# Kernel tuning notes

Measured on AMD Instinct MI355X. Metric: run time of the kernel, lower is better.

Reference implementation:

```python
import jax, jax.numpy as jnp
from jax import lax
import numpy as np

D_MODEL = 1024
BATCH = 8
SEQ = 2048
DEPTH = 1
DEC_BATCH = 32
DEC_SEQ = 64
PAST_LEN = 4096

CHUNK = 64
Q_BLOCK = 128
FOX_HEADS = 8
FOX_DIM = 64
MLA_HEADS = 8
MLA_NOPE = 64
MLA_ROPE = 32
MLA_VDIM = 64
Q_LORA = 384
KV_LORA = 256
D_FF = 2816
CONV_W = 3
ROPE_THETA = 10000.0
EPS = 1e-6
NEG = -1e30

FOX_W = FOX_HEADS * FOX_DIM
MLA_W = MLA_HEADS * MLA_VDIM
D_MIX = FOX_W + MLA_W
IN_SIZES = [FOX_W, FOX_W, FOX_W, FOX_HEADS, Q_LORA, KV_LORA, MLA_ROPE]
D_IN = sum(IN_SIZES)
IN_SPLIT_POINTS = [int(s) for s in np.cumsum(IN_SIZES)[:-1]]


def rmsnorm(x, g):
    xf = x.astype(jnp.float32)
    y = xf * lax.rsqrt(jnp.mean(xf * xf, axis=-1, keepdims=True) + EPS)
    return (y * g.astype(jnp.float32)).astype(x.dtype)


def rope(x, pos):
    half = MLA_ROPE // 2
    inv = ROPE_THETA ** (-jnp.arange(half, dtype=jnp.float32) / half)
    ang = pos.astype(jnp.float32)[:, None] * inv[None, :]
    cos = jnp.cos(ang)[:, None, :]
    sin = jnp.sin(ang)[:, None, :]
    xf = x.astype(jnp.float32)
    x1, x2 = xf[..., :half], xf[..., half:]
    return jnp.concatenate([x1 * cos - x2 * sin, x1 * sin + x2 * cos], axis=-1).astype(x.dtype)


def over_query_blocks(attend, q_side, q_pos):
    T = q_pos.shape[0]
    blk = min(Q_BLOCK, T)
    nb = T // blk

    def split(a):
        return jnp.moveaxis(a.reshape(a.shape[0], nb, blk, *a.shape[2:]), 1, 0)

    xs = (tuple(split(a) for a in q_side), q_pos.reshape(nb, blk))
    out = lax.map(lambda b: attend(*b[0], b[1]), xs)
    out = jnp.moveaxis(out, 0, 1)
    return out.reshape(out.shape[0], T, *out.shape[3:])


def fox_attend(q, k, v, fq, fk, q_pos, k_pos):
    s = jnp.einsum('bqhd,bkhd->bhqk', q, k, preferred_element_type=jnp.float32) * (FOX_DIM ** -0.5)
    s = s + jnp.transpose(fq, (0, 2, 1))[:, :, :, None] - jnp.transpose(fk, (0, 2, 1))[:, :, None, :]
    mask = k_pos[None, :] <= q_pos[:, None]
    p = jax.nn.softmax(jnp.where(mask, s, NEG), axis=-1)
    return jnp.einsum('bhqk,bkhd->bqhd', p.astype(v.dtype), v)


def mla_attend(q_lat, q_rope, q_pos, c_kv, k_rope, k_pos, w_uv):
    s = (jnp.einsum('bqhc,bkc->bhqk', q_lat, c_kv, preferred_element_type=jnp.float32)
         + jnp.einsum('bqhr,bkr->bhqk', q_rope, k_rope, preferred_element_type=jnp.float32))
    s = s * ((MLA_NOPE + MLA_ROPE) ** -0.5)
    mask = (k_pos // CHUNK)[None, :] <= (q_pos // CHUNK)[:, None]
    p = jax.nn.softmax(jnp.where(mask, s, NEG), axis=-1)
    o_lat = jnp.einsum('bhqk,bkc->bqhc', p.astype(c_kv.dtype), c_kv)
    return jnp.einsum('bqhc,chd->bqhd', o_lat, w_uv)


def layer(x, past, lp):
    (g_attn, w_in, b_f, g_q, w_q_up, g_kv, w_uk, w_uv, w_out,
     g_ffn, w_up, conv_w, conv_b, w_down) = lp
    pk, pv, plogf, pc, pkr, pconv = past
    B, T, _ = x.shape
    P = pk.shape[1]
    q_pos = P + jnp.arange(T, dtype=jnp.int32)
    k_pos = jnp.arange(P + T, dtype=jnp.int32)

    h = rmsnorm(x, g_attn)
    z = h @ w_in
    q, k, v, f_lin, q_c, c_kv, k_r = jnp.split(z, IN_SPLIT_POINTS, axis=-1)

    q = q.reshape(B, T, FOX_HEADS, FOX_DIM)
    k = k.reshape(B, T, FOX_HEADS, FOX_DIM)
    v = v.reshape(B, T, FOX_HEADS, FOX_DIM)
    logf = jax.nn.log_sigmoid(f_lin.astype(jnp.float32) + b_f.astype(jnp.float32))
    plogf32 = plogf.astype(jnp.float32)
    f_past = jnp.cumsum(plogf32, axis=1)
    f_new = jnp.sum(plogf32, axis=1, keepdims=True) + jnp.cumsum(logf, axis=1)
    f_keys = jnp.concatenate([f_past, f_new], axis=1)
    k_all = jnp.concatenate([pk.astype(k.dtype), k], axis=1)
    v_all = jnp.concatenate([pv.astype(v.dtype), v], axis=1)
    fox = over_query_blocks(
        lambda qb, fb, pb: fox_attend(qb, k_all, v_all, fb, f_keys, pb, k_pos),
        (q, f_new), q_pos)

    q_full = (rmsnorm(q_c, g_q) @ w_q_up).reshape(B, T, MLA_HEADS, MLA_NOPE + MLA_ROPE)
    q_nope = q_full[..., :MLA_NOPE]
    q_rope = rope(q_full[..., MLA_NOPE:], q_pos)
    q_lat = jnp.einsum('bthd,chd->bthc', q_nope, w_uk)
    c_kv = rmsnorm(c_kv, g_kv)
    k_r = rope(k_r[:, :, None, :], q_pos)[:, :, 0, :]
    c_all = jnp.concatenate([pc.astype(c_kv.dtype), c_kv], axis=1)
    kr_all = jnp.concatenate([pkr.astype(k_r.dtype), k_r], axis=1)
    mla = over_query_blocks(
        lambda lb, rb, pb: mla_attend(lb, rb, pb, c_all, kr_all, k_pos, w_uv),
        (q_lat, q_rope), q_pos)

    mixed = jnp.concatenate([fox.reshape(B, T, FOX_W), mla.reshape(B, T, MLA_W)], axis=-1)
    x = x + mixed @ w_out

    u = rmsnorm(x, g_ffn) @ w_up
    up = jnp.concatenate([pconv.astype(u.dtype), u], axis=1)
    uc = conv_b + sum(conv_w[j] * up[:, j:j + T] for j in range(CONV_W))
    gate, val = jnp.split(uc, 2, axis=-1)
    x = x + (jax.nn.silu(gate) * val) @ w_down
    conv_new = up[:, -(CONV_W - 1):]
    return x, (k, v, logf, c_kv, k_r, conv_new)


def setup_inputs(seed: int = 0) -> dict:
    key = jax.random.key(seed)
    ks = jax.random.split(key, 32)
    f32 = jnp.float32
    nrm = lambda k, s: jax.random.normal(k, s, f32)
    return {
        "x_prompt": nrm(ks[0], (BATCH, SEQ, D_MODEL)),
        "x_sample": nrm(ks[1], (DEC_BATCH, DEC_SEQ, D_MODEL)),
        "cache_fox_k": nrm(ks[2], (DEPTH, DEC_BATCH, PAST_LEN, FOX_HEADS, FOX_DIM)),
        "cache_fox_v": nrm(ks[3], (DEPTH, DEC_BATCH, PAST_LEN, FOX_HEADS, FOX_DIM)),
        "cache_fox_logf": jax.nn.log_sigmoid(2.0 + 0.5 * nrm(ks[4], (DEPTH, DEC_BATCH, PAST_LEN, FOX_HEADS))),
        "cache_mla_latent": nrm(ks[5], (DEPTH, DEC_BATCH, PAST_LEN, KV_LORA)),
        "cache_mla_krope": nrm(ks[6], (DEPTH, DEC_BATCH, PAST_LEN, MLA_ROPE)),
        "state_ffn_conv": nrm(ks[7], (DEPTH, DEC_BATCH, CONV_W - 1, 2 * D_FF)),
        "attn_norm": 1.0 + 0.05 * nrm(ks[8], (DEPTH, D_MODEL)),
        "w_in": nrm(ks[9], (DEPTH, D_MODEL, D_IN)) * D_MODEL ** -0.5,
        "b_forget": 2.0 + 0.5 * nrm(ks[10], (DEPTH, FOX_HEADS)),
        "q_norm": 1.0 + 0.05 * nrm(ks[11], (DEPTH, Q_LORA)),
        "w_q_up": nrm(ks[12], (DEPTH, Q_LORA, MLA_HEADS * (MLA_NOPE + MLA_ROPE))) * Q_LORA ** -0.5,
        "kv_norm": 1.0 + 0.05 * nrm(ks[13], (DEPTH, KV_LORA)),
        "w_uk": nrm(ks[14], (DEPTH, KV_LORA, MLA_HEADS, MLA_NOPE)) * KV_LORA ** -0.5,
        "w_uv": nrm(ks[15], (DEPTH, KV_LORA, MLA_HEADS, MLA_VDIM)) * KV_LORA ** -0.5,
        "w_out": nrm(ks[16], (DEPTH, D_MIX, D_MODEL)) * D_MIX ** -0.5,
        "ffn_norm": 1.0 + 0.05 * nrm(ks[17], (DEPTH, D_MODEL)),
        "w_up": nrm(ks[18], (DEPTH, D_MODEL, 2 * D_FF)) * D_MODEL ** -0.5,
        "conv_w": nrm(ks[19], (DEPTH, CONV_W, 2 * D_FF)) * CONV_W ** -0.5,
        "conv_b": 0.01 * nrm(ks[20], (DEPTH, 2 * D_FF)),
        "w_down": nrm(ks[21], (DEPTH, D_FF, D_MODEL)) * D_FF ** -0.5,
        "final_norm": 1.0 + 0.05 * nrm(ks[22], (D_MODEL,)),
    }


def reference(x_prompt, x_sample, cache_fox_k, cache_fox_v, cache_fox_logf, cache_mla_latent,
              cache_mla_krope, state_ffn_conv, attn_norm, w_in, b_forget, q_norm, w_q_up, kv_norm,
              w_uk, w_uv, w_out, ffn_norm, w_up, conv_w, conv_b, w_down, final_norm):
    hp, hs = x_prompt, x_sample
    Bp = x_prompt.shape[0]
    dt = x_prompt.dtype
    new_p, new_s = [], []
    for l in range(DEPTH):
        lp = (attn_norm[l], w_in[l], b_forget[l], q_norm[l], w_q_up[l], kv_norm[l], w_uk[l], w_uv[l],
              w_out[l], ffn_norm[l], w_up[l], conv_w[l], conv_b[l], w_down[l])
        no_past = (jnp.zeros((Bp, 0, FOX_HEADS, FOX_DIM), dt), jnp.zeros((Bp, 0, FOX_HEADS, FOX_DIM), dt),
                   jnp.zeros((Bp, 0, FOX_HEADS), jnp.float32), jnp.zeros((Bp, 0, KV_LORA), dt),
                   jnp.zeros((Bp, 0, MLA_ROPE), dt), jnp.zeros((Bp, CONV_W - 1, 2 * D_FF), dt))
        hp, st_p = layer(hp, no_past, lp)
        past = (cache_fox_k[l], cache_fox_v[l], cache_fox_logf[l], cache_mla_latent[l],
                cache_mla_krope[l], state_ffn_conv[l])
        hs, st_s = layer(hs, past, lp)
        new_p.append(st_p)
        new_s.append(st_s)
    y_prompt = rmsnorm(hp, final_norm)
    y_sample = rmsnorm(hs, final_norm)
    fox_k_p, fox_v_p, fox_logf_p, mla_latent_p, mla_krope_p, ffn_conv_p = [jnp.stack(f) for f in zip(*new_p)]
    fox_k_s, fox_v_s, fox_logf_s, mla_latent_s, mla_krope_s, ffn_conv_s = [jnp.stack(f) for f in zip(*new_s)]
    return (y_prompt, y_sample,
            fox_k_p, fox_v_p, fox_logf_p, mla_latent_p, mla_krope_p, ffn_conv_p,
            fox_k_s, fox_v_s, fox_logf_s, mla_latent_s, mla_krope_s, ffn_conv_s)
```

## Files before the change

kernel.hip:

```cpp
#include <hip/hip_runtime.h>
#include <cstdio>
#include <cstdint>
namespace pg8 {
#define PG8_LAS __attribute__((address_space(3)))
typedef unsigned short bf16_t;
typedef short bf16x8 __attribute__((ext_vector_type(8)));
typedef float f32x4 __attribute__((ext_vector_type(4)));
typedef unsigned u32x4 __attribute__((ext_vector_type(4)));
constexpr int BM = 256, BK = 64, HALF = 128, HTB = HALF * BK * 2  , STAGE_BYTES = 8 * HTB, NXCD = 8, WGM = 8;

__host__ __device__ __forceinline__ int lds_byte(int r, int c) { const int st = (r >> 4) * 2 + (c >> 5), rr = r & 15, cc = c & 31, ob = rr * 64 + cc * 2; return st * 1024 + (ob ^ (((ob >> 9) & 1) << 5)); }
__host__ __device__ __forceinline__ void stage_rc(int b, int& R, int& C) { const int st = b / 1024, sb = b % 1024, swz = sb ^ (((sb >> 9) & 1) << 5); R = (st >> 1) * 16 + swz / 64; C = (st & 1) * 32 + (swz % 64) / 2; }
__host__ __device__ __forceinline__ int perm32(int rho) { const int n = rho >> 4, i = rho & 15; return 8 * (i >> 2) + 4 * n + (i & 3); }

struct Unit { int pm, pn, k0, nkt, sl; };
struct Gemm { const bf16_t* A; const bf16_t* Bt; int M, N, K; };

struct StaticOrder {
    int nM, nN, nwg, G, c, nkt;
    __host__ __device__ void init(int M, int N, int K, int G_, int c_) { nM = M / BM; nN = N / BM; nwg = nM * nN; G = G_; c = c_; nkt = K / BK; }
    __host__ __device__ bool next(int i, Unit& u) const {
        const long L = (long)i * G + c; if (L >= nwg) return false;
        int wgid = (int)L; { const int q = nwg / NXCD, r = nwg % NXCD, xcd = wgid % NXCD, off = wgid / NXCD; wgid = (xcd < r ? xcd * (q + 1) : r * (q + 1) + (xcd - r) * q) + off; }
        const int nig = WGM * nN, gid = wgid / nig, fm = gid * WGM, gsz = (nM - fm) < WGM ? (nM - fm) : WGM;
// ... 208 lines not shown
        sum = 0u; cnt = 0u; mine = 0u;
#pragma unroll
        for (unsigned j = 0; j < 16; ++j) { const unsigned c = xb_ld(&bar[XB_XCNT(j)]); sum += c; cnt += (c > 0u) ? 1u : 0u; mine = (j == x) ? c : mine; }
        if (sum == G) break;
        __builtin_amdgcn_s_sleep(1);
        if ((++sp & 255u) == 0u) { if (xb_ld(&bar[XB_TMO])) break; if (sp > XB_SPIN_CAP) { atomicAdd(&bar[XB_TMO], 1u); break; } }
    }
    nloc = mine > 0u ? mine : 1u; nx = cnt > 0u ? cnt : 1u;
}

__device__ __forceinline__ void xcd_barrier(const XcdBarrier& b) {
    asm volatile("s_waitcnt vmcnt(0)" ::: "memory");
    __syncthreads();
    if (threadIdx.x == 0) {
        unsigned* bar = b.bar;
        __builtin_amdgcn_s_waitcnt(0);
        unsigned nloc = b.st[0], nx = b.st[1];
        if (nloc == 0u) { xcd_barrier_complete(bar, b.x, nloc, nx); b.st[0] = nloc; b.st[1] = nx; }
        const unsigned old = xb_add(&bar[XB_XSUB(b.x)], 1u);
        const unsigned gen = old / nloc;
        if (old + 1u == (gen + 1u) * nloc) {
            __builtin_amdgcn_fence(__ATOMIC_RELEASE, "agent");
            asm volatile("s_waitcnt vmcnt(0)" ::: "memory");
            const unsigned og = xb_add(&bar[XB_TOP], 1u);
            const unsigned tg = og / nx;
            if (og + 1u == (tg + 1u) * nx) xb_add(&bar[XB_TOPGEN], 1u);
            else XB_SPIN(xb_ld(&bar[XB_TOPGEN]) == tg, bar);
            __builtin_amdgcn_fence(__ATOMIC_ACQUIRE, "agent");
            xb_add(&bar[XB_XGEN(b.x)], 1u);
            asm volatile("s_waitcnt vmcnt(0)" ::: "memory");
        } else {
            XB_SPIN(xb_ld(&bar[XB_XGEN(b.x)]) == gen, bar);
            __builtin_amdgcn_fence(__ATOMIC_ACQUIRE, "agent");
            asm volatile("s_waitcnt vmcnt(0)" ::: "memory");
        }
    }
    __syncthreads();
}

template <int MODE> __device__ __forceinline__ int srccol(int n) {
    if (MODE == 0) return n;
    if (MODE == 2) return ((n & 16) ? DFF : 0) + 16 * (n >> 5) + (n & 15);
    if (n < 1536) return n;
    if (n < 1920) return 1544 + (n - 1536);
    if (n < 2176) return 1928 + (n - 1920);
    if (n < 2208) return 2184 + (n - 2176);
    if (n < 2216) return 1536 + (n - 2208);
    return -1;
}
template <int MODE>
__device__ __forceinline__ void tr_item(const float* W, int K, int Nsrc, int Ndst, bf16* WT, int row_off, LAS float* scr, int item, int lane) {
    const int nblk = Ndst / 32, kb = item / nblk, nb = item % nblk, k0 = 64 * kb, n0 = 32 * nb;
    const int sc = srccol<MODE>(n0 + (lane & 31));
#pragma unroll 8
    for (int i = 0; i < 32; ++i) { const int kk = 2 * i + (lane >> 5); scr[kk * 33 + (lane & 31)] = sc >= 0 ? W[(size_t)(k0 + kk) * Nsrc + sc] : 0.f; }
    lds_wait();
    const int c = lane & 7;
#pragma unroll
    for (int j = 0; j < 4; ++j) { const int n = (lane >> 3) + 8 * j; const LAS float* s = scr + (8 * c) * 33 + n;
        u32x4 o; o.x = pk2(s[0 * 33], s[1 * 33]); o.y = pk2(s[2 * 33], s[3 * 33]); o.z = pk2(s[4 * 33], s[5 * 33]); o.w = pk2(s[6 * 33], s[7 * 33]);
        *(u32x4*)(WT + (size_t)(row_off + n0 + n) * K + k0 + 8 * c) = o; }
    lds_wait();
}
template <bool OUTF>
__device__ __forceinline__ void rms_row(const float* xrow, const float* g, void* orow, int lane, const float* slab = nullptr, int nslab = 0, size_t slab_stride = 0) {
    const f32x4* xr = (const f32x4*)xrow + lane; const f32x4* gr = (const f32x4*)g + lane;
    f32x4 v[4]; float s = 0.f;
#pragma unroll
    for (int j = 0; j < 4; ++j) v[j] = xr[64 * j];
    for (int k = 0; k < nslab; ++k) { const f32x4* sr = (const f32x4*)(slab + (size_t)k * slab_stride) + lane;
#pragma unroll
        for (int j = 0; j < 4; ++j) v[j] += sr[64 * j]; }
#pragma unroll
    for (int j = 0; j < 4; ++j) { s += (v[j].x * v[j].x + v[j].y * v[j].y) + (v[j].z * v[j].z + v[j].w * v[j].w); }
    const float rstd = rsqrtf(wave_sum(s) * (1.f / DM) + EPS);
#pragma unroll
    for (int j = 0; j < 4; ++j) { const f32x4 gv = gr[64 * j]; const f32x4 o = v[j] * rstd * gv;
        if (OUTF) ((f32x4*)orow)[64 * j + lane] = o;
        else ((u32x2*)orow)[64 * j + lane] = (u32x2){pk2(o.x, o.y), pk2(o.z, o.w)}; }
}
__device__ __forceinline__ void cvt_stream(const float* src, bf16* dst, size_t n4, size_t gtid, size_t gthreads) {
    size_t i = gtid;
    for (; i + 7 * gthreads < n4; i += 8 * gthreads) {
        f32x4 v[8];
#pragma unroll
        for (int k = 0; k < 8; ++k) v[k] = __builtin_nontemporal_load((const f32x4*)src + i + k * gthreads);
#pragma unroll
        for (int k = 0; k < 8; ++k) ((u32x2*)dst)[i + k * gthreads] = (u32x2){pk2(v[k].x, v[k].y), pk2(v[k].z, v[k].w)};
    }
    for (; i < n4; i += gthreads) { const f32x4 v = ((const f32x4*)src)[i]; ((u32x2*)dst)[i] = (u32x2){pk2(v.x, v.y), pk2(v.z, v.w)}; }
}
__device__ __forceinline__ float wave_incl_scan(float v, int lane) {
#pragma unroll
    for (int o = 1; o < 64; o <<= 1) { const float t = __shfl_up(v, o); if (lane >= o) v += t; }
    return v;
}

template <int NCH>
__device__ __forceinline__ void scan_seq(const float* src, float* dst, float base, int lane, LAS float* scr) {
    float v[NCH];
#pragma unroll
    for (int c = 0; c < NCH; ++c) v[c] = src[(size_t)(64 * c + lane) * 8];
#pragma unroll
    for (int c = 0; c < NCH; ++c) { v[c] = wave_incl_scan(v[c], lane); if (lane == 63) scr[c] = v[c]; }
    lds_wait();
    const float st = wave_incl_scan(lane < NCH ? scr[lane] : 0.f, lane);
    lds_wait();
#pragma unroll
    for (int c = 0; c < NCH; ++c) { const float carry = c ? __builtin_bit_cast(float, __builtin_amdgcn_readlane(__builtin_bit_cast(int, st), c ? c - 1 : 0)) : 0.f; dst[64 * c + lane] = (v[c] + carry + base) * LOG2E; }
}
__device__ __forceinline__ void p0_prologue(const Args& A, LAS unsigned char* lds) {
    const int tid = threadIdx.x, lane = tid & 63, wave = tid >> 6;
    const int G = gridDim.x, gw = blockIdx.x * NWAVES + wave, NGW = G * NWAVES;
    unsigned char* ws = A.ws;
    LAS float* scr = (LAS float*)(lds + wave * 16384);
    constexpr int I_IN = (DM / 64) * (NZ / 32), I_Q = (384 / 64) * (768 / 32), I_UK = (256 / 64) * (512 / 32), I_OUT = (DM / 64) * (DM / 32),
                  I_UP = (DM / 64) * (DFF2 / 32), I_DN = (DFF / 64) * (DM / 32);
    constexpr int NITEMS = I_IN + I_Q + 2 * I_UK + I_OUT + I_UP + I_DN;
    for (int it = gw; it < NITEMS; it += NGW) {
        int r = it;
        if (r < I_IN) { tr_item<1>(A.in[9], DM, DIN, NZ, (bf16*)(ws + WS_WIN), 0, scr, r, lane); continue; } r -= I_IN;
        if (r < I_Q) { tr_item<0>(A.in[12], 384, 768, 768, (bf16*)(ws + WS_WQ), 0, scr, r, lane); continue; } r -= I_Q;
        if (r < I_UK) { tr_item<0>(A.in[14], 256, 512, 512, (bf16*)(ws + WS_WKV), 0, scr, r, lane); continue; } r -= I_UK;
        if (r < I_UK) { tr_item<0>(A.in[15], 256, 512, 512, (bf16*)(ws + WS_WKV), 512, scr, r, lane); continue; } r -= I_UK;
        if (r < I_OUT) { tr_item<0>(A.in[16], DM, DM, DM, (bf16*)(ws + WS_WOUT), 0, scr, r, lane); continue; } r -= I_OUT;
        if (r < I_UP) { tr_item<2>(A.in[18], DM, DFF2, DFF2, (bf16*)(ws + WS_WUP), 0, scr, r, lane); continue; } r -= I_UP;
        tr_item<0>(A.in[21], DFF, DM, DM, (bf16*)(ws + WS_WDOWN), 0, scr, r, lane);
    }
    for (int it = gw; it < 8 * 12 * 8; it += NGW) {
        const int h = it / 96, kt = (it % 96) / 8, ct = it % 8; const int r32 = lane & 31, hi2 = lane >> 5;
        const float* wq = A.in[12] + (size_t)(kt * 32 + r32) * 768 + h * 96 + 8 * hi2; const float* uk = A.in[14] + (size_t)(ct * 32 + r32) * 512 + h * 64 + 8 * hi2;
        f32x16 acc = {};
#pragma unroll
        for (int st = 0; st < 4; ++st) {
            const f32x4 a0 = *(const f32x4*)(wq + 16 * st), a1 = *(const f32x4*)(wq + 16 * st + 4), b0 = *(const f32x4*)(uk + 16 * st), b1 = *(const f32x4*)(uk + 16 * st + 4);
            const u32x4 aw = {pk2(a0.x, a0.y), pk2(a0.z, a0.w), pk2(a1.x, a1.y), pk2(a1.z, a1.w)}, bw = {pk2(b0.x, b0.y), pk2(b0.z, b0.w), pk2(b1.x, b1.y), pk2(b1.z, b1.w)};
            acc = __builtin_amdgcn_mfma_f32_32x32x16_bf16(__builtin_bit_cast(bf16x8, aw), __builtin_bit_cast(bf16x8, bw), acc, 0, 0, 0);
        }
        bf16* o = (bf16*)(ws + WS_WQA) + (size_t)(h * 256 + ct * 32 + r32) * 384 + kt * 32 + 4 * hi2;
#pragma unroll
        for (int q = 0; q < 4; ++q) st_bf4(o + 8 * q, (f32x4){acc[4 * q], acc[4 * q + 1], acc[4 * q + 2], acc[4 * q + 3]});
    }
    for (int m = gw; m < TOK; m += NGW) {
        const float* xr = m < TP ? A.in[0] + (size_t)m * DM : A.in[1] + (size_t)(m - TP) * DM;
        rms_row<false>(xr, A.in[8], (bf16*)(ws + WS_H) + (size_t)m * DM, lane);
    }
    {
        const int gt = blockIdx.x * NTHREADS + tid, GT = G * NTHREADS;
        for (int i = gt; i < 2112 * 16; i += GT) {
            const int pidx = i >> 4, k = i & 15; const int pos = pidx < 2048 ? pidx : PAST + (pidx - 2048);
            const float inv = exp2f(-(float)k * (13.287712379549449f / 16.f));
            const float ang = (float)pos * inv;
            const float kq = floorf(ang * 0.15915494309189535f);
            float r = fmaf(-kq, 6.2831854820251465f, ang); r = fmaf(-kq, -1.7484555e-7f, r);
            const float rev = r * 0.15915494309189535f;
            ((f32x2*)(ws + WS_CS))[i] = (f32x2){__builtin_amdgcn_cosf(rev), __builtin_amdgcn_sinf(rev)};
        }
    }
    for (int sq = (wave == 0 ? (int)blockIdx.x : NBS * 8); sq < NBS * 8; sq += G) {
        const int b = sq >> 3, h = sq & 7; const float* lf = A.in[4] + (size_t)b * PAST * 8 + h; float* Fo = (float*)(ws + WS_FS) + (size_t)sq * KVS;
        scan_seq<PAST / 64>(lf, Fo, 0.f, lane, scr);
    }
    {
        const size_t gt = (size_t)blockIdx.x * NTHREADS + tid, GT = (size_t)G * NTHREADS;
        cvt_stream(A.in[5], (bf16*)(ws + WS_LATPAST), (size_t)NPAST * 256 / 4, gt, GT);
        cvt_stream(A.in[6], (bf16*)(ws + WS_KRPAST), (size_t)NPAST * 32 / 4, gt, GT);
    }
}

__device__ __forceinline__ void rope4(f32x4& x1, f32x4& x2, const float* cs  ) {
    const f32x4 a = ((const f32x4*)cs)[0], b = ((const f32x4*)cs)[1];
    const f32x4 c = {a.x, a.z, b.x, b.z}, s = {a.y, a.w, b.y, b.w};
    const f32x4 o1 = x1 * c - x2 * s, o2 = x1 * s + x2 * c; x1 = o1; x2 = o2;
}
__device__ __forceinline__ float log_sigmoid(float x) { return fminf(x, 0.f) - log1pf(__expf(-fabsf(x))); }

struct EpiZ {
    static constexpr bool PERM = false, AFTER_DRAIN = false;
    bf16 *qfox, *knew, *vnew, *krnew; float* zbuf; float* out; const float* cs; const float* bfg;
    __device__ __forceinline__ void operator()(const f32x4 (&acc)[2][2][4][2], const pg8::Unit& u, int wr, int wc, int fr, int fq) const {
        const bool smp = u.pm >= TP / 256;
        const int row0 = u.pm * 256 + wr * 64 + fr;
#pragma unroll
        for (int bj = 0; bj < 2; ++bj) {
            const int cg = u.pn * 256 + bj * 128 + wc * 32;
            const int c0 = cg + 4 * fq;
#pragma unroll
            for (int ai = 0; ai < 2; ++ai)
#pragma unroll
                for (int m = 0; m < 4; ++m) {
                    const int row = row0 + ai * 128 + m * 16; const size_t lr = smp ? (size_t)(row - TP) : (size_t)row;
                    f32x4 v0 = acc[ai][bj][m][0], v1 = acc[ai][bj][m][1];
                    if (cg < 512) { const float sc = 0.125f * LOG2E; st_bf4(qfox + (size_t)row * 512 + c0, v0 * sc); st_bf4(qfox + (size_t)row * 512 + c0 + 16, v1 * sc); }
                    else if (cg < 1024) { const int c = c0 - 512; float* o = out + (smp ? O_KS : O_KP) + lr * 512 + c; *(f32x4*)o = v0; *(f32x4*)(o + 16) = v1;
                        st_bf4(knew + (size_t)row * 512 + c, v0); st_bf4(knew + (size_t)row * 512 + c + 16, v1); }
                    else if (cg < 1536) { const int c = c0 - 1024; float* o = out + (smp ? O_VS : O_VP) + lr * 512 + c; *(f32x4*)o = v0; *(f32x4*)(o + 16) = v1;
                        st_bf4(vnew + (size_t)row * 512 + c, v0); st_bf4(vnew + (size_t)row * 512 + c + 16, v1); }
                    else if (cg < 2176) { float* z = zbuf + (size_t)row * ZW + (c0 - 1536); *(f32x4*)z = v0; *(f32x4*)(z + 16) = v1; }
                    else if (cg == 2176) {
                        const int pidx = smp ? 2048 + ((row - TP) & 63) : (row & 2047);
                        rope4(v0, v1, cs + ((size_t)pidx * 16 + 4 * fq) * 2);
                        float* o = out + (smp ? O_KRS : O_KRP) + lr * 32 + 4 * fq; *(f32x4*)o = v0; *(f32x4*)(o + 16) = v1;
                        st_bf4(krnew + (size_t)row * 32 + 4 * fq, v0); st_bf4(krnew + (size_t)row * 32 + 4 * fq + 16, v1);
                    } else if (cg == 2208) {
                        if (fq < 2) { const f32x4 b = *(const f32x4*)(bfg + 4 * fq);
                            f32x4 lf; lf.x = log_sigmoid(v0.x + b.x); lf.y = log_sigmoid(v0.y + b.y); lf.z = log_sigmoid(v0.z + b.z); lf.w = log_sigmoid(v0.w + b.w);
                            *(f32x4*)(out + (smp ? O_LFS : O_LFP) + lr * 8 + 4 * fq) = lf; }
                    }
                }
        }
    }
};
struct EpiBf {
    static constexpr bool PERM = true, AFTER_DRAIN = false;
    bf16* O; int ldc; float sc;
    __device__ __forceinline__ void operator()(const f32x4 (&acc)[2][2][4][2], const pg8::Unit& u, int wr, int wc, int fr, int fq) const {
        const int row0 = u.pm * 256 + wr * 64 + fr;
#pragma unroll
        for (int ai = 0; ai < 2; ++ai)
#pragma unroll
            for (int m = 0; m < 4; ++m) { bf16* rp = O + (size_t)(row0 + ai * 128 + m * 16) * ldc + u.pn * 256 + wc * 32 + 8 * fq;
#pragma unroll
                for (int bj = 0; bj < 2; ++bj) { const f32x4 v0 = acc[ai][bj][m][0] * sc, v1 = acc[ai][bj][m][1] * sc;
                    *(u32x4*)(rp + bj * 128) = (u32x4){pk2(v0.x, v0.y), pk2(v0.z, v0.w), pk2(v1.x, v1.y), pk2(v1.z, v1.w)}; } }
    }
};
constexpr int DN_SL = 8;
template <int NKT  >
struct SplitOrder {
    int G, c;
    __device__ __forceinline__ bool next(int i, pg8::Unit& u) const {
        const int L = i * G + c; if (L >= 256 + 32 * DN_SL) return false;
        const bool full = L < 256; const int r = full ? L : L - 256, x = r & 7, y = r >> 3;
        pg8::Unit t; t.pm = full ? 8 * x + (y & 7) : 64 + x; t.pn = full ? (y >> 3) : (y & 3); const int sl = y >> 2;
        if (NKT == 44) { t.k0 = full ? 0 : (sl < 6 ? 6 * sl : 36 + 4 * (sl - 6)); t.nkt = full ? 44 : (sl < 6 ? 6 : 4); }
        else { t.k0 = full ? 0 : 2 * sl; t.nkt = full ? 16 : 2; }
        t.sl = full ? -1 : sl;
        u = t; return true;
    }
    __device__ __forceinline__ void a_ready(const pg8::Unit&) const {}
    __device__ __forceinline__ void done(const pg8::Unit&) const {}
};
typedef SplitOrder<44> DownOrder;
struct EpiDown {
    static constexpr bool PERM = false, AFTER_DRAIN = false;
    const float* x1; float* x2; float* slab;
    __device__ __forceinline__ void operator()(const f32x4 (&acc)[2][2][4][2], const pg8::Unit& u, int wr, int wc, int fr, int fq) const {
        const int row0 = u.pm * 256 + wr * 64 + fr; const bool part = u.sl >= 0;
#pragma unroll
        for (int ai = 0; ai < 2; ++ai)
#pragma unroll
            for (int m = 0; m < 4; ++m) { const int row = row0 + ai * 128 + m * 16; const int cb = u.pn * 256 + wc * 32 + 4 * fq;
                if (part) { float* op = slab + ((size_t)u.sl * TS + (row - TP)) * DM + cb;
#pragma unroll
                    for (int bj = 0; bj < 2; ++bj)
#pragma unroll
                        for (int n = 0; n < 2; ++n) *(f32x4*)(op + bj * 128 + n * 16) = acc[ai][bj][m][n]; }
                else { const float* bp = x1 + (size_t)row * DM + cb; float* op = x2 + (size_t)row * DM + cb;
#pragma unroll
                    for (int bj = 0; bj < 2; ++bj)
#pragma unroll
                        for (int n = 0; n < 2; ++n) *(f32x4*)(op + bj * 128 + n * 16) = *(const f32x4*)(bp + bj * 128 + n * 16) + acc[ai][bj][m][n]; } }
    }
};
struct EpiOut {
    static constexpr bool PERM = false, AFTER_DRAIN = false;
    const float* b0; const float* b1; float* O; bf16* H; const float* g; float* rowss; float* slab;
    __device__ __forceinline__ void operator()(const f32x4 (&acc)[2][2][4][2], const pg8::Unit& u, int wr, int wc, int fr, int fq) const {
        const int row0 = u.pm * 256 + wr * 64 + fr; const bool smp = u.pm >= TP / 256; const int cb = u.pn * 256 + wc * 32 + 4 * fq;
        if (u.sl >= 0) {
#pragma unroll
            for (int ai = 0; ai < 2; ++ai)
#pragma unroll
                for (int m = 0; m < 4; ++m) { float* sp = slab + ((size_t)u.sl * TS + (row0 + ai * 128 + m * 16 - TP)) * DM + cb;
#pragma unroll
                    for (int bj = 0; bj < 2; ++bj)
#pragma unroll
                        for (int n = 0; n < 2; ++n) *(f32x4*)(sp + bj * 128 + n * 16) = acc[ai][bj][m][n]; }
            return;
        }
        f32x4 gv[2][2];
#pragma unroll
        for (int bj = 0; bj < 2; ++bj)
#pragma unroll
            for (int n = 0; n < 2; ++n) gv[bj][n] = *(const f32x4*)(g + cb + bj * 128 + n * 16);
#pragma unroll
        for (int ai = 0; ai < 2; ++ai)
#pragma unroll
            for (int m = 0; m < 4; ++m) { const int row = row0 + ai * 128 + m * 16;
                const float* bp = (smp ? b1 + (size_t)(row - TP) * DM : b0 + (size_t)row * DM) + cb; float* op = O + (size_t)row * DM + cb; bf16* hp = H + (size_t)row * DM + cb;
                float ss = 0.f;
#pragma unroll
                for (int bj = 0; bj < 2; ++bj)
#pragma unroll
                    for (int n = 0; n < 2; ++n) { const f32x4 x = *(const f32x4*)(bp + bj * 128 + n * 16) + acc[ai][bj][m][n]; *(f32x4*)(op + bj * 128 + n * 16) = x;
                        ss += (x.x * x.x + x.y * x.y) + (x.z * x.z + x.w * x.w); st_bf4(hp + bj * 128 + n * 16, x * gv[bj][n]); }
                ss += __shfl_xor(ss, 16); ss += __shfl_xor(ss, 32);
                if (fq == 0) rowss[(size_t)row * 16 + u.pn * 4 + wc] = ss;
            }
    }
};
struct EpiRes {
    static constexpr bool PERM = false, AFTER_DRAIN = false;
    const float* b0; const float* b1; float* O;
    __device__ __forceinline__ void operator()(const f32x4 (&acc)[2][2][4][2], const pg8::Unit& u, int wr, int wc, int fr, int fq) const {
        const int row0 = u.pm * 256 + wr * 64 + fr; const bool smp = u.pm >= TP / 256;
#pragma unroll
        for (int ai = 0; ai < 2; ++ai)
#pragma unroll
            for (int m = 0; m < 4; ++m) { const int row = row0 + ai * 128 + m * 16; const int cb = u.pn * 256 + wc * 32 + 4 * fq;
                const float* bp = (smp ? b1 + (size_t)(row - TP) * DM : b0 + (size_t)row * DM) + cb; float* op = O + (size_t)row * DM + cb;
#pragma unroll
                for (int bj = 0; bj < 2; ++bj)
#pragma unroll
                    for (int n = 0; n < 2; ++n) *(f32x4*)(op + bj * 128 + n * 16) = *(const f32x4*)(bp + bj * 128 + n * 16) + acc[ai][bj][m][n]; }
    }
};


__device__ __forceinline__ float silu(float g) { return g * __builtin_amdgcn_rcpf(1.f + fast_exp2(-g * LOG2E)); }
template <int CTRL> __device__ __forceinline__ float dpp_mov(float old, float src) {
    return __builtin_bit_cast(float, __builtin_amdgcn_update_dpp(__builtin_bit_cast(int, old), __builtin_bit_cast(int, src), CTRL, 0xf, 0xf, false)); }
__device__ __forceinline__ f32x4 rows_m1(f32x4 cur, f32x4 prev) { f32x4 o;
#pragma unroll
    for (int e = 0; e < 4; ++e) o[e] = dpp_mov<0x111>(dpp_mov<0x121>(0.f, prev[e]), cur[e]);
    return o; }
__device__ __forceinline__ f32x4 rows_m2(f32x4 cur, f32x4 prev) { f32x4 o;
#pragma unroll
    for (int e = 0; e < 4; ++e) o[e] = dpp_mov<0x112>(dpp_mov<0x122>(0.f, prev[e]), cur[e]);
    return o; }
struct EpiGlu {
    static constexpr bool PERM = false, AFTER_DRAIN = false;
    bf16* act; float* edge; const float* cw; const float* cb; const float* rowss;
    __device__ __forceinline__ void operator()(const f32x4 (&acc)[2][2][4][2], const pg8::Unit& u, int wr, int wc, int fr, int fq) const {
        float rstd[2][4];
#pragma unroll
        for (int ai = 0; ai < 2; ++ai)
#pragma unroll
            for (int m = 0; m < 4; ++m) rstd[ai][m] = rowss[u.pm * 256 + ai * 128 + wr * 64 + m * 16 + fr];
#pragma unroll
        for (int bj = 0; bj < 2; ++bj) {
            const int j = 16 * ((u.pn * 256 + bj * 128 + wc * 32) >> 5) + 4 * fq;
            const f32x4 w0g = *(const f32x4*)(cw + j), w1g = *(const f32x4*)(cw + DFF2 + j), w2g = *(const f32x4*)(cw + 2 * DFF2 + j), bg = *(const f32x4*)(cb + j);
            const f32x4 w0v = *(const f32x4*)(cw + DFF + j), w1v = *(const f32x4*)(cw + DFF2 + DFF + j), w2v = *(const f32x4*)(cw + 2 * DFF2 + DFF + j), bv = *(const f32x4*)(cb + DFF + j);
#pragma unroll
            for (int ai = 0; ai < 2; ++ai) {
                const int blk = u.pm * 4 + ai * 2 + wr; const int row0 = blk * 64 + fr;
#pragma unroll
                for (int m = 0; m < 4; ++m) {
                    const f32x4 gc = acc[ai][bj][m][0] * rstd[ai][m], vc = acc[ai][bj][m][1] * rstd[ai][m];
                    const f32x4 gp = acc[ai][bj][m ? m - 1 : 0][0] * rstd[ai][m ? m - 1 : 0], vp = acc[ai][bj][m ? m - 1 : 0][1] * rstd[ai][m ? m - 1 : 0];
                    const f32x4 g1 = rows_m1(gc, gp), g2 = rows_m2(gc, gp), v1 = rows_m1(vc, vp), v2 = rows_m2(vc, vp);
// ... 92 lines not shown
struct AttnArgs {
    const bf16* Q; int qstride;
    const void *Ka_past, *Ka_new; int kastride;
    const bf16 *Kb_past, *Kb_new; int kbstride;
    const void *V_past, *V_new; int vstride;
    const float *Fq, *Fk;
    bf16* O; int ostride;
    int P, qpos0, nkv;
    const float* cs;
};
__device__ __forceinline__ int crow(int r, int hi) { return (r & 3) + 8 * (r >> 2) + 4 * hi; }
__device__ __forceinline__ s16x4 tr_read(const LAS unsigned char* p) { typedef short v4i16 __attribute__((ext_vector_type(4))); return __builtin_bit_cast(s16x4, __builtin_amdgcn_ds_read_tr16_b64_v4i16((LAS v4i16*)p)); }

template <int DQK, bool FOX, int QS, int KS, bool F32>
__device__ __forceinline__ void attn_unit(const AttnArgs& a, LAS unsigned char* lds_base) {
    LAS unsigned char* const lds = lds_base;
    static_assert(QS * KS == NWAVES, "8 waves");
    constexpr int KRB = (DQK + 8) * 2, VRB = 144, NKK = DQK / 16;
    constexpr int OFF_V = 64 * KS * KRB, OFF_F = OFF_V + 64 * KS * VRB, OFF_Q = OFF_F + 64 * KS * 4, OFF_END = OFF_Q + QS * NKK * 1024;
    constexpr bool QLDS = KS > 1;
    static_assert(OFF_END <= 131072, "attention LDS");
    int tid = threadIdx.x; asm volatile("" : "+v"(tid));
    const int lane = tid & 63, q32 = lane & 31, hi = lane >> 5; const int wid = __builtin_amdgcn_readfirstlane(tid >> 6);
    const int qs = wid % QS, ks = wid / QS;
    const int NT = (a.nkv + 64 * KS - 1) / (64 * KS);
    const int qmin = a.qpos0 + qs * 32, qpos = qmin + q32;
    bf16x8 qf[NKK];
    { const bf16* qp = a.Q + (size_t)(qs * 32 + q32) * a.qstride + hi * 8;
#pragma unroll
      for (int kk = 0; kk < NKK; ++kk) qf[kk] = *(const bf16x8*)(qp + kk * 16); }
    if (DQK == 96) {
        const int pidx = qpos < SEQ ? qpos : SEQ + (qpos - PAST);
        const f32x4* cp = (const f32x4*)(a.cs + ((size_t)pidx * 16 + 8 * hi) * 2);
        const u32x4 w1 = __builtin_bit_cast(u32x4, qf[NKK - 2]), w2 = __builtin_bit_cast(u32x4, qf[NKK - 1]); u32x4 r1, r2;
#pragma unroll
        for (int j = 0; j < 4; ++j) { const f32x4 c = cp[j];
            const float a0 = bflo(w1[j]), a1 = bfhi(w1[j]), b0 = bflo(w2[j]), b1 = bfhi(w2[j]);
            r1[j] = pk2(a0 * c.x - b0 * c.y, a1 * c.z - b1 * c.w); r2[j] = pk2(a0 * c.y + b0 * c.x, a1 * c.w + b1 * c.z); }
        qf[NKK - 2] = __builtin_bit_cast(bf16x8, r1); qf[NKK - 1] = __builtin_bit_cast(bf16x8, r2);
    }
    LAS unsigned char* qlds = lds + OFF_Q + qs * (NKK * 1024) + lane * 16;
    if (QLDS) {
#pragma unroll
        for (int kk = 0; kk < NKK; ++kk) *(LAS bf16x8*)(qlds + kk * 1024) = qf[kk];
    }
    const float fqv = FOX ? a.Fq[qs * 32 + q32] : 0.f;
    float mrun = -1e30f, lsum = 0.f; f32x16 o0 = {}, o1 = {};
    u32x4 rka[KS], rv[F32 ? 1 : KS]; u32x4 rkb[(DQK == 96) ? (KS + 1) / 2 : 1]; float rf = 0.f;
    f32x4 fka[F32 ? KS : 1][2], fva[F32 ? KS : 1][2];
    const int lrow = tid >> 3, lch = tid & 7;
    const int brow = (tid & 255) >> 2, bch = tid & 3;
    auto load_k = [&](int T) {
        const int jT = T * KS * 64; const bool past = jT < a.P; const size_t r0 = (size_t)(past ? jT : jT - a.P);
        if (F32) { const float* kp = (const float*)(past ? a.Ka_past : a.Ka_new) + (r0 + lrow) * a.kastride + lch * 8;
#pragma unroll
            for (int s = 0; s < KS; ++s) if (jT + s * 64 < a.nkv) { const f32x4* p4 = (const f32x4*)(kp + (size_t)s * 64 * a.kastride); fka[F32 ? s : 0][0] = p4[0]; fka[F32 ? s : 0][1] = p4[1]; } }
        else { const bf16* kp = (const bf16*)(past ? a.Ka_past : a.Ka_new) + (r0 + lrow) * a.kastride + lch * 8;
#pragma unroll
            for (int s = 0; s < KS; ++s) if (jT + s * 64 < a.nkv) rka[s] = *(const u32x4*)(kp + (size_t)s * 64 * a.kastride); }
        if (DQK == 96) { const bf16* bp = (past ? a.Kb_past : a.Kb_new) + (r0 + (tid >> 8) * 64 + brow) * a.kbstride + bch * 8;
#pragma unroll
            for (int i = 0; i < (KS + 1) / 2; ++i) { const int s = 2 * i + (tid >> 8); if (s < KS && jT + s * 64 < a.nkv) rkb[i] = *(const u32x4*)(bp + (size_t)i * 128 * a.kbstride); }
        }
        if (FOX) { const int j = jT + tid; if (tid < 64 * KS && j < a.nkv) rf = a.Fk[j]; }
    };
    auto cvt_k = [&]() {
        if (F32) {
#pragma unroll
            for (int s = 0; s < KS; ++s) { const f32x4 k0 = fka[F32 ? s : 0][0], k1 = fka[F32 ? s : 0][1]; rka[s] = (u32x4){pk2(k0.x, k0.y), pk2(k0.z, k0.w), pk2(k1.x, k1.y), pk2(k1.z, k1.w)}; }
        }
    };
    auto load_v = [&](int T) {
        const int jT = T * KS * 64; const bool past = jT < a.P; const size_t r0 = (size_t)(past ? jT : jT - a.P);
        if (F32) { const float* vp = (const float*)(past ? a.V_past : a.V_new) + (r0 + lrow) * a.vstride + lch * 8;
#pragma unroll
            for (int s = 0; s < KS; ++s) if (jT + s * 64 < a.nkv) { const f32x4* p4 = (const f32x4*)(vp + (size_t)s * 64 * a.vstride); fva[F32 ? s : 0][0] = p4[0]; fva[F32 ? s : 0][1] = p4[1]; } }
        else { const bf16* vp = (const bf16*)(past ? a.V_past : a.V_new) + (r0 + lrow) * a.vstride + lch * 8;
#pragma unroll
            for (int s = 0; s < KS; ++s) if (jT + s * 64 < a.nkv) rv[F32 ? 0 : s] = *(const u32x4*)(vp + (size_t)s * 64 * a.vstride); }
    };
    constexpr bool DB = (KS == 1);
    static_assert(!DB || OFF_Q <= 32768, "double buffer stride");
    auto store_tile = [&](int T) {
        LAS unsigned char* const lds = lds_base + (DB ? (T & 1) * 32768 : 0);
#pragma unroll
        for (int s = 0; s < KS; ++s) { const int j0 = (T * KS + s) * 64;
            if (j0 < a.nkv) {
                *(LAS u32x4*)(lds + (s * 64 + lrow) * KRB + lch * 16) = rka[s];
                if (F32) { const f32x4 v0 = fva[F32 ? s : 0][0], v1 = fva[F32 ? s : 0][1];
                    *(LAS u32x4*)(lds + OFF_V + (s * 64 + lrow) * VRB + lch * 16) = (u32x4){pk2(v0.x, v0.y), pk2(v0.z, v0.w), pk2(v1.x, v1.y), pk2(v1.z, v1.w)}; }
                else *(LAS u32x4*)(lds + OFF_V + (s * 64 + lrow) * VRB + lch * 16) = rv[F32 ? 0 : s]; } }
        if (DQK == 96) {
#pragma unroll
            for (int i = 0; i < (KS + 1) / 2; ++i) { const int s = 2 * i + (tid >> 8); const int j0 = (T * KS + s) * 64;
                if (s < KS && j0 < a.nkv) *(LAS u32x4*)(lds + (s * 64 + brow) * KRB + 128 + bch * 16) = rkb[i]; }
        }
        if (FOX) { if (tid < 64 * KS) *(LAS float*)(lds + OFF_F + tid * 4) = rf; }
    };
    load_k(0); cvt_k(); load_v(0);
    const LAS unsigned char* kbase0 = lds + (ks * 64 + q32) * KRB + hi * 16;
    const LAS unsigned char* vbase0 = lds + OFF_V + (ks * 64 + 4 * hi + ((lane & 15) >> 2)) * VRB + (16 * ((lane >> 4) & 1) + 4 * (lane & 3)) * 2;
    const LAS unsigned char* fbase0 = lds + OFF_F + (ks * 64 + 4 * hi) * 4;
    if (DB) { store_tile(0); __syncthreads(); }
    for (int T = 0; T < NT; ++T) {
        if (!DB) { __syncthreads(); store_tile(T); __syncthreads(); }
        const int bo = DB ? (T & 1) * 32768 : 0;
        const LAS unsigned char* kbase = kbase0 + bo; const LAS unsigned char* vbase = vbase0 + bo; const LAS unsigned char* fbase = fbase0 + bo;
        if (T + 1 < NT) load_k(T + 1);
        __builtin_amdgcn_sched_barrier(0);
        const int tt = T * KS + ks; const int j0 = tt * 64;
        const bool valid = (j0 < a.nkv) && (FOX ? (j0 <= qmin + 31) : (tt <= (qmin >> 6)));
        bf16x8 pb[4];
        if (valid) {
            f32x16 p0 = {}, p1 = {};
#pragma unroll
            for (int kk = 0; kk < NKK; ++kk) {
                const bf16x8 k0 = *(const LAS bf16x8*)(kbase + kk * 32), k1 = *(const LAS bf16x8*)(kbase + 32 * KRB + kk * 32);
                const bf16x8 qv = QLDS ? *(const LAS bf16x8*)(qlds + kk * 1024) : qf[kk];
                p0 = __builtin_amdgcn_mfma_f32_32x32x16_bf16(k0, qv, p0, 0, 0, 0);
                p1 = __builtin_amdgcn_mfma_f32_32x32x16_bf16(k1, qv, p1, 0, 0, 0);
            }
            if (FOX) {
#pragma unroll
                for (int g = 0; g < 4; ++g) { const f32x4 f0 = *(const LAS f32x4*)(fbase + g * 32), f1 = *(const LAS f32x4*)(fbase + 128 + g * 32);
#pragma unroll
                    for (int e = 0; e < 4; ++e) { p0[4 * g + e] += fqv - f0[e]; p1[4 * g + e] += fqv - f1[e]; } }
                if (j0 + 63 > qmin) {
#pragma unroll
                    for (int r = 0; r < 16; ++r) { const int kv = j0 + crow(r, hi); if (kv > qpos) p0[r] = -1e30f; if (kv + 32 > qpos) p1[r] = -1e30f; }
                }
            }
            float mt = fmaxf(p0[0], p1[0]);
#pragma unroll
            for (int r = 1; r < 16; ++r) mt = fmaxf(mt, fmaxf(p0[r], p1[r]));
            mt = fmaxf(mt, __shfl_xor(mt, 32));
            const float mnew = fmaxf(mrun, mt), alpha = fast_exp2(mrun - mnew); mrun = mnew;
            float ps = 0.f;
#pragma unroll
            for (int r = 0; r < 16; ++r) { p0[r] = fast_exp2(p0[r] - mnew); p1[r] = fast_exp2(p1[r] - mnew); ps += p0[r] + p1[r]; }
            lsum = lsum * alpha + ps;
            if (__builtin_amdgcn_ballot_w64(alpha != 1.f)) { o0 = o0 * alpha; o1 = o1 * alpha; }
#pragma unroll
            for (int s = 0; s < 2; ++s) {
                u32x4 w0 = {pk2(p0[8 * s], p0[8 * s + 1]), pk2(p0[8 * s + 2], p0[8 * s + 3]), pk2(p0[8 * s + 4], p0[8 * s + 5]), pk2(p0[8 * s + 6], p0[8 * s + 7])};
// ... 478 lines not shown
```

Baseline: 1.154 ms.

## Batch global loads in weight transpose, rmsnorm, epilogues and fp32 KV tile staging

Several memory-level-parallelism tweaks are combined. The weight transpose now loads all 32 values into registers before writing them to LDS. The input rmsnorm processes three rows per wave with interleaved reductions, and the residual epilogues issue all residual loads before the adds and stores. For fp32 cache K/V, each lane reads two 16-byte pieces 32 floats apart instead of adjacent ones, so accesses across lanes are more coalesced, and it stores them to LDS as two 8-byte halves. Register pressure rises, and the split LDS stores could add bank conflicts or extra store instructions.

```diff
diff --git a/kernel.hip b/kernel.hip
--- a/kernel.hip
+++ b/kernel.hip
@@ -284,8 +284,11 @@
 __device__ __forceinline__ void tr_item(const float* W, int K, int Nsrc, int Ndst, bf16* WT, int row_off, LAS float* scr, int item, int lane) {
     const int nblk = Ndst / 32, kb = item / nblk, nb = item % nblk, k0 = 64 * kb, n0 = 32 * nb;
     const int sc = srccol<MODE>(n0 + (lane & 31));
-#pragma unroll 8
-    for (int i = 0; i < 32; ++i) { const int kk = 2 * i + (lane >> 5); scr[kk * 33 + (lane & 31)] = sc >= 0 ? W[(size_t)(k0 + kk) * Nsrc + sc] : 0.f; }
+    float wv[32];
+#pragma unroll
+    for (int i = 0; i < 32; ++i) { const int kk = 2 * i + (lane >> 5); wv[i] = W[(size_t)(k0 + kk) * Nsrc + (sc >= 0 ? sc : 0)]; }
+#pragma unroll
+    for (int i = 0; i < 32; ++i) { const int kk = 2 * i + (lane >> 5); scr[kk * 33 + (lane & 31)] = sc >= 0 ? wv[i] : 0.f; }
     lds_wait();
     const int c = lane & 7;
 #pragma unroll
@@ -310,6 +313,26 @@
     for (int j = 0; j < 4; ++j) { const f32x4 gv = gr[64 * j]; const f32x4 o = v[j] * rstd * gv;
         if (OUTF) ((f32x4*)orow)[64 * j + lane] = o;
         else ((u32x2*)orow)[64 * j + lane] = (u32x2){pk2(o.x, o.y), pk2(o.z, o.w)}; }
+}
+__device__ __forceinline__ void rms_row3(const float* x0, const float* x1, const float* x2, const float* g, bf16* o0, bf16* o1, bf16* o2, int lane) {
+    const f32x4* xp[3] = {(const f32x4*)x0 + lane, (const f32x4*)x1 + lane, (const f32x4*)x2 + lane}; bf16* op[3] = {o0, o1, o2};
+    f32x4 v[3][4]; float ss[3];
+#pragma unroll
+    for (int u = 0; u < 3; ++u)
+#pragma unroll
+        for (int j = 0; j < 4; ++j) v[u][j] = xp[u][64 * j];
+#pragma unroll
+    for (int u = 0; u < 3; ++u) { ss[u] = 0.f;
+#pragma unroll
+        for (int j = 0; j < 4; ++j) ss[u] += (v[u][j].x * v[u][j].x + v[u][j].y * v[u][j].y) + (v[u][j].z * v[u][j].z + v[u][j].w * v[u][j].w); }
+#pragma unroll
+    for (int o = 1; o < 64; o <<= 1) {
+#pragma unroll
+        for (int u = 0; u < 3; ++u) ss[u] += __shfl_xor(ss[u], o); }
+#pragma unroll
+    for (int j = 0; j < 4; ++j) { const f32x4 gv = ((const f32x4*)g)[64 * j + lane];
+#pragma unroll
+        for (int u = 0; u < 3; ++u) { const f32x4 o = v[u][j] * rsqrtf(ss[u] * (1.f / DM) + EPS) * gv; ((u32x2*)op[u])[64 * j + lane] = (u32x2){pk2(o.x, o.y), pk2(o.z, o.w)}; } }
 }
 __device__ __forceinline__ void cvt_stream(const float* src, bf16* dst, size_t n4, size_t gtid, size_t gthreads) {
     size_t i = gtid;
@@ -373,9 +396,12 @@
 #pragma unroll
         for (int q = 0; q < 4; ++q) st_bf4(o + 8 * q, (f32x4){acc[4 * q], acc[4 * q + 1], acc[4 * q + 2], acc[4 * q + 3]});
     }
-    for (int m = gw; m < TOK; m += NGW) {
-        const float* xr = m < TP ? A.in[0] + (size_t)m * DM : A.in[1] + (size_t)(m - TP) * DM;
-        rms_row<false>(xr, A.in[8], (bf16*)(ws + WS_H) + (size_t)m * DM, lane);
+    {
+        bf16* H = (bf16*)(ws + WS_H); int m = gw;
+        for (; m + 2 * NGW < TOK; m += 3 * NGW) { const int m1 = m + NGW, m2 = m + 2 * NGW;
+            rms_row3(m < TP ? A.in[0] + (size_t)m * DM : A.in[1] + (size_t)(m - TP) * DM, m1 < TP ? A.in[0] + (size_t)m1 * DM : A.in[1] + (size_t)(m1 - TP) * DM,
+                     m2 < TP ? A.in[0] + (size_t)m2 * DM : A.in[1] + (size_t)(m2 - TP) * DM, A.in[8], H + (size_t)m * DM, H + (size_t)m1 * DM, H + (size_t)m2 * DM, lane); }
+        for (; m < TOK; m += NGW) rms_row<false>(m < TP ? A.in[0] + (size_t)m * DM : A.in[1] + (size_t)(m - TP) * DM, A.in[8], H + (size_t)m * DM, lane);
     }
     {
         const int gt = blockIdx.x * NTHREADS + tid, GT = G * NTHREADS;
@@ -478,21 +504,34 @@
     static constexpr bool PERM = false, AFTER_DRAIN = false;
     const float* x1; float* x2; float* slab;
     __device__ __forceinline__ void operator()(const f32x4 (&acc)[2][2][4][2], const pg8::Unit& u, int wr, int wc, int fr, int fq) const {
-        const int row0 = u.pm * 256 + wr * 64 + fr; const bool part = u.sl >= 0;
-#pragma unroll
-        for (int ai = 0; ai < 2; ++ai)
-#pragma unroll
-            for (int m = 0; m < 4; ++m) { const int row = row0 + ai * 128 + m * 16; const int cb = u.pn * 256 + wc * 32 + 4 * fq;
-                if (part) { float* op = slab + ((size_t)u.sl * TS + (row - TP)) * DM + cb;
+        const int row0 = u.pm * 256 + wr * 64 + fr; const int cb = u.pn * 256 + wc * 32 + 4 * fq;
+        if (u.sl >= 0) {
+#pragma unroll
+            for (int ai = 0; ai < 2; ++ai)
+#pragma unroll
+                for (int m = 0; m < 4; ++m) { float* op = slab + ((size_t)u.sl * TS + (row0 + ai * 128 + m * 16 - TP)) * DM + cb;
 #pragma unroll
                     for (int bj = 0; bj < 2; ++bj)
 #pragma unroll
                         for (int n = 0; n < 2; ++n) *(f32x4*)(op + bj * 128 + n * 16) = acc[ai][bj][m][n]; }
-                else { const float* bp = x1 + (size_t)row * DM + cb; float* op = x2 + (size_t)row * DM + cb;
-#pragma unroll
-                    for (int bj = 0; bj < 2; ++bj)
-#pragma unroll
-                        for (int n = 0; n < 2; ++n) *(f32x4*)(op + bj * 128 + n * 16) = *(const f32x4*)(bp + bj * 128 + n * 16) + acc[ai][bj][m][n]; } }
+            return;
+        }
+#pragma unroll
+        for (int ai = 0; ai < 2; ++ai) {
+            f32x4 xb[4][2][2];
+#pragma unroll
+            for (int m = 0; m < 4; ++m) { const float* bp = x1 + (size_t)(row0 + ai * 128 + m * 16) * DM + cb;
+#pragma unroll
+                for (int bj = 0; bj < 2; ++bj)
+#pragma unroll
+                    for (int n = 0; n < 2; ++n) xb[m][bj][n] = *(const f32x4*)(bp + bj * 128 + n * 16); }
+#pragma unroll
+            for (int m = 0; m < 4; ++m) { float* op = x2 + (size_t)(row0 + ai * 128 + m * 16) * DM + cb;
+#pragma unroll
+                for (int bj = 0; bj < 2; ++bj)
+#pragma unroll
+                    for (int n = 0; n < 2; ++n) *(f32x4*)(op + bj * 128 + n * 16) = xb[m][bj][n] + acc[ai][bj][m][n]; }
+        }
     }
 };
 struct EpiOut {
@@ -517,19 +556,26 @@
 #pragma unroll
             for (int n = 0; n < 2; ++n) gv[bj][n] = *(const f32x4*)(g + cb + bj * 128 + n * 16);
 #pragma unroll
-        for (int ai = 0; ai < 2; ++ai)
-#pragma unroll
-            for (int m = 0; m < 4; ++m) { const int row = row0 + ai * 128 + m * 16;
-                const float* bp = (smp ? b1 + (size_t)(row - TP) * DM : b0 + (size_t)row * DM) + cb; float* op = O + (size_t)row * DM + cb; bf16* hp = H + (size_t)row * DM + cb;
+        for (int aim = 0; aim < 4; ++aim) { const int ai = aim >> 1, mb = (aim & 1) * 2;
+            f32x4 xb[2][2][2];
+#pragma unroll
+            for (int mm = 0; mm < 2; ++mm) { const int row = row0 + ai * 128 + (mb + mm) * 16; const float* bp = (smp ? b1 + (size_t)(row - TP) * DM : b0 + (size_t)row * DM) + cb;
+#pragma unroll
+                for (int bj = 0; bj < 2; ++bj)
+#pragma unroll
+                    for (int n = 0; n < 2; ++n) xb[mm][bj][n] = *(const f32x4*)(bp + bj * 128 + n * 16); }
+#pragma unroll
+            for (int mm = 0; mm < 2; ++mm) { const int m = mb + mm; const int row = row0 + ai * 128 + m * 16; float* op = O + (size_t)row * DM + cb; bf16* hp = H + (size_t)row * DM + cb;
                 float ss = 0.f;
 #pragma unroll
                 for (int bj = 0; bj < 2; ++bj)
 #pragma unroll
-                    for (int n = 0; n < 2; ++n) { const f32x4 x = *(const f32x4*)(bp + bj * 128 + n * 16) + acc[ai][bj][m][n]; *(f32x4*)(op + bj * 128 + n * 16) = x;
+                    for (int n = 0; n < 2; ++n) { const f32x4 x = xb[mm][bj][n] + acc[ai][bj][m][n]; *(f32x4*)(op + bj * 128 + n * 16) = x;
                         ss += (x.x * x.x + x.y * x.y) + (x.z * x.z + x.w * x.w); st_bf4(hp + bj * 128 + n * 16, x * gv[bj][n]); }
                 ss += __shfl_xor(ss, 16); ss += __shfl_xor(ss, 32);
                 if (fq == 0) rowss[(size_t)row * 16 + u.pn * 4 + wc] = ss;
             }
+        }
     }
 };
 struct EpiRes {
@@ -728,9 +774,9 @@
     const int brow = (tid & 255) >> 2, bch = tid & 3;
     auto load_k = [&](int T) {
         const int jT = T * KS * 64; const bool past = jT < a.P; const size_t r0 = (size_t)(past ? jT : jT - a.P);
-        if (F32) { const float* kp = (const float*)(past ? a.Ka_past : a.Ka_new) + (r0 + lrow) * a.kastride + lch * 8;
-#pragma unroll
-            for (int s = 0; s < KS; ++s) if (jT + s * 64 < a.nkv) { const f32x4* p4 = (const f32x4*)(kp + (size_t)s * 64 * a.kastride); fka[F32 ? s : 0][0] = p4[0]; fka[F32 ? s : 0][1] = p4[1]; } }
+        if (F32) { const float* kp = (const float*)(past ? a.Ka_past : a.Ka_new) + (r0 + lrow) * a.kastride + lch * 4;
+#pragma unroll
+            for (int s = 0; s < KS; ++s) if (jT + s * 64 < a.nkv) { const f32x4* p4 = (const f32x4*)(kp + (size_t)s * 64 * a.kastride); fka[F32 ? s : 0][0] = p4[0]; fka[F32 ? s : 0][1] = p4[8]; } }
         else { const bf16* kp = (const bf16*)(past ? a.Ka_past : a.Ka_new) + (r0 + lrow) * a.kastride + lch * 8;
 #pragma unroll
             for (int s = 0; s < KS; ++s) if (jT + s * 64 < a.nkv) rka[s] = *(const u32x4*)(kp + (size_t)s * 64 * a.kastride); }
@@ -748,9 +794,9 @@
     };
     auto load_v = [&](int T) {
         const int jT = T * KS * 64; const bool past = jT < a.P; const size_t r0 = (size_t)(past ? jT : jT - a.P);
-        if (F32) { const float* vp = (const float*)(past ? a.V_past : a.V_new) + (r0 + lrow) * a.vstride + lch * 8;
-#pragma unroll
-            for (int s = 0; s < KS; ++s) if (jT + s * 64 < a.nkv) { const f32x4* p4 = (const f32x4*)(vp + (size_t)s * 64 * a.vstride); fva[F32 ? s : 0][0] = p4[0]; fva[F32 ? s : 0][1] = p4[1]; } }
+        if (F32) { const float* vp = (const float*)(past ? a.V_past : a.V_new) + (r0 + lrow) * a.vstride + lch * 4;
+#pragma unroll
+            for (int s = 0; s < KS; ++s) if (jT + s * 64 < a.nkv) { const f32x4* p4 = (const f32x4*)(vp + (size_t)s * 64 * a.vstride); fva[F32 ? s : 0][0] = p4[0]; fva[F32 ? s : 0][1] = p4[8]; } }
         else { const bf16* vp = (const bf16*)(past ? a.V_past : a.V_new) + (r0 + lrow) * a.vstride + lch * 8;
 #pragma unroll
             for (int s = 0; s < KS; ++s) if (jT + s * 64 < a.nkv) rv[F32 ? 0 : s] = *(const u32x4*)(vp + (size_t)s * 64 * a.vstride); }
@@ -762,10 +808,10 @@
 #pragma unroll
         for (int s = 0; s < KS; ++s) { const int j0 = (T * KS + s) * 64;
             if (j0 < a.nkv) {
-                *(LAS u32x4*)(lds + (s * 64 + lrow) * KRB + lch * 16) = rka[s];
-                if (F32) { const f32x4 v0 = fva[F32 ? s : 0][0], v1 = fva[F32 ? s : 0][1];
-                    *(LAS u32x4*)(lds + OFF_V + (s * 64 + lrow) * VRB + lch * 16) = (u32x4){pk2(v0.x, v0.y), pk2(v0.z, v0.w), pk2(v1.x, v1.y), pk2(v1.z, v1.w)}; }
-                else *(LAS u32x4*)(lds + OFF_V + (s * 64 + lrow) * VRB + lch * 16) = rv[F32 ? 0 : s]; } }
+                if (F32) { const f32x4 v0 = fva[F32 ? s : 0][0], v1 = fva[F32 ? s : 0][1]; LAS unsigned char* kr = lds + (s * 64 + lrow) * KRB + lch * 8; LAS unsigned char* vr = lds + OFF_V + (s * 64 + lrow) * VRB + lch * 8;
+                    *(LAS u32x2*)kr = (u32x2){rka[s].x, rka[s].y}; *(LAS u32x2*)(kr + 64) = (u32x2){rka[s].z, rka[s].w};
+                    *(LAS u32x2*)vr = (u32x2){pk2(v0.x, v0.y), pk2(v0.z, v0.w)}; *(LAS u32x2*)(vr + 64) = (u32x2){pk2(v1.x, v1.y), pk2(v1.z, v1.w)}; }
+                else { *(LAS u32x4*)(lds + (s * 64 + lrow) * KRB + lch * 16) = rka[s]; *(LAS u32x4*)(lds + OFF_V + (s * 64 + lrow) * VRB + lch * 16) = rv[F32 ? 0 : s]; } } }
         if (DQK == 96) {
 #pragma unroll
             for (int i = 0; i < (KS + 1) / 2; ++i) { const int s = 2 * i + (tid >> 8); const int j0 = (T * KS + s) * 64;
```

Result: no change. 1.152 ms (-0.2%).
